# Optimization experiments

Measured on AMD Instinct MI355X. Metric: run time of the kernel, lower is better.

Reference implementation:

```python
"""Hybrid decoder trunk: DEPTH layers, each with a macaron pair of half-step SwiGLU FFNs around one parallel-branch token-mixing sub-layer.

The token-mixing sub-layer runs four causal mixers side by side on the same normalised input:
  A: forgetting attention (FoX), 4 heads.
  B: short gated convolution (LFM2 style, width 3).
  C: Conformer convolution module (GLU, depthwise width 31, LayerNorm, swish).
  D: sliding-window GQA, window 128, with attention sinks and a T5 relative bias.
All four take their inputs from one combined input projection. Each branch is projected to D_MODEL, gated per channel by a sigmoid, summed, and passed through one output projection.
Every sub-layer uses sandwich RMSNorm. A per-layer input embedding is added after the second FFN.

Inputs:
  x: (BATCH, SEQ, D_MODEL)
  p: (DEPTH, BATCH, SEQ, 256)
Output: (BATCH, SEQ, D_MODEL)
"""
import math
import jax, jax.numpy as jnp
from jax import lax

D_MODEL = 1024
BATCH = 32
SEQ = 2048
DEPTH = 4

HEAD_DIM = 64
A_HEADS = 4
A_WIDTH = A_HEADS * HEAD_DIM
B_WIDTH = 256
SHORT_CONV = 3
C_WIDTH = 256
CONF_CONV = 31
D_Q_HEADS = 8
D_KV_HEADS = 2
D_GROUP = D_Q_HEADS // D_KV_HEADS
D_WIDTH = D_Q_HEADS * HEAD_DIM
D_KV_WIDTH = D_KV_HEADS * HEAD_DIM
WINDOW = 128
Q_BLOCK = 128
N_BRANCH = 4
REL_BUCKETS = 32
REL_MAX_DIST = 128
PLE_DIM = 256
D_FF = 2816
EPS = 1e-6
NEG_INF = -1e30

A_QKV_END = 3 * A_WIDTH
A_F_END = A_QKV_END + A_HEADS
B_END = A_F_END + 3 * B_WIDTH
C_END = B_END + 2 * C_WIDTH
D_END = C_END + D_WIDTH + 2 * D_KV_WIDTH
N_IN = D_END + N_BRANCH * D_MODEL


def rms_norm(x, g):
    xf = x.astype(jnp.float32)
    y = xf * lax.rsqrt(jnp.mean(xf * xf, axis=-1, keepdims=True) + EPS)
    return (y * g.astype(jnp.float32)).astype(x.dtype)


def layer_norm(x, g, b):
    xf = x.astype(jnp.float32)
    mu = jnp.mean(xf, axis=-1, keepdims=True)
    xc = xf - mu
    y = xc * lax.rsqrt(jnp.mean(xc * xc, axis=-1, keepdims=True) + EPS)
    return (y * g.astype(jnp.float32) + b.astype(jnp.float32)).astype(x.dtype)


def swiglu_ffn(x, w_gu, w_down):
    gate, up = jnp.split(x @ w_gu, 2, axis=-1)
    return (jax.nn.silu(gate) * up) @ w_down


def causal_depthwise_conv(x, w):
    K, C = w.shape
    return lax.conv_general_dilated(
        x, w[:, None, :].astype(x.dtype), window_strides=(1,), padding=[(K - 1, 0)],
        dimension_numbers=('NWC', 'WIO', 'NWC'), feature_group_count=C)


def t5_causal_bucket(dist):
    max_exact = REL_BUCKETS // 2
    large = max_exact + (jnp.log(jnp.maximum(dist, 1).astype(jnp.float32) / max_exact)
                         / math.log(REL_MAX_DIST / max_exact)
                         * (REL_BUCKETS - max_exact)).astype(jnp.int32)
    large = jnp.minimum(large, REL_BUCKETS - 1)
    return jnp.where(dist < max_exact, dist, large)


def forgetting_attention(q, k, v, log_f):
    S, d = q.shape[1], q.shape[3]
    c = jnp.transpose(jnp.cumsum(log_f, axis=1), (0, 2, 1))
    scale = d ** -0.5
    outs = []
    for blk in range(S // Q_BLOCK):
        q0 = blk * Q_BLOCK
        end = q0 + Q_BLOCK
        s = jnp.einsum('bqhd,bkhd->bhqk', q[:, q0:end], k[:, :end]).astype(jnp.float32) * scale
        decay = c[:, :, q0:end, None] - c[:, :, None, :end]
        causal = (q0 + jnp.arange(Q_BLOCK))[:, None] >= jnp.arange(end)[None, :]
        s = jnp.where(causal, s + decay, NEG_INF)
        pr = jax.nn.softmax(s, axis=-1).astype(v.dtype)
        outs.append(jnp.einsum('bhqk,bkhd->bqhd', pr, v[:, :end]))
    return jnp.concatenate(outs, axis=1)


def sliding_window_attention(q, k, v, sinks, band_bias):
    Bn, S, _, d = q.shape
    nb = S // Q_BLOCK
    qb = q.reshape(Bn, nb, Q_BLOCK, D_KV_HEADS, D_GROUP, d)

    def band(t):
        tb = t.reshape(Bn, nb, Q_BLOCK, D_KV_HEADS, d)
        prev = jnp.concatenate([jnp.zeros_like(tb[:, :1]), tb[:, :-1]], axis=1)
        return jnp.concatenate([prev, tb], axis=2)

    kb, vb = band(k), band(v)
    s = jnp.einsum('bnqkgd,bnskd->bnkgqs', qb, kb).astype(jnp.float32) * d ** -0.5
    s = s + band_bias.reshape(D_KV_HEADS, D_GROUP, Q_BLOCK, 2 * Q_BLOCK)
    kj = jnp.arange(2 * Q_BLOCK)[None, :]
    dist = jnp.arange(Q_BLOCK)[:, None] + Q_BLOCK - kj
    in_window = (dist >= 0) & (dist < WINDOW)
    key_pos = jnp.arange(nb)[:, None] * Q_BLOCK - Q_BLOCK + kj
    valid = in_window[None] & (key_pos >= 0)[:, None, :]
    s = jnp.where(valid[None, :, None, None], s, NEG_INF)
    sink = sinks.astype(jnp.float32).reshape(1, 1, D_KV_HEADS, D_GROUP, 1, 1)
    m = jnp.maximum(jnp.max(s, axis=-1, keepdims=True), sink)
    e = jnp.exp(s - m)
    pr = (e / (jnp.sum(e, axis=-1, keepdims=True) + jnp.exp(sink - m))).astype(v.dtype)
    out = jnp.einsum('bnkgqs,bnskd->bnqkgd', pr, vb)
    return out.reshape(Bn, S, D_Q_HEADS * d)


def setup_inputs(seed: int = 0) -> dict:
    key = jax.random.key(seed)
    ks = iter(jax.random.split(key, 48))

    def nrm(shape, scale):
        return scale * jax.random.normal(next(ks), shape, jnp.float32)

    def gain(shape):
        return 1.0 + nrm(shape, 0.05)

    D, F = D_MODEL, D_FF
    return {
        'x': nrm((BATCH, SEQ, D), 1.0),
        'p': nrm((DEPTH, BATCH, SEQ, PLE_DIM), 1.0),
        'ffn1_norm_pre': gain((DEPTH, D)),
        'ffn1_w_gu': nrm((DEPTH, D, 2 * F), D ** -0.5),
        'ffn1_w_down': nrm((DEPTH, F, D), F ** -0.5),
        'ffn1_norm_post': gain((DEPTH, D)),
        'mix_norm_pre': gain((DEPTH, D)),
        'w_in': nrm((DEPTH, D, N_IN), D ** -0.5),
        'b_forget': 3.0 + nrm((DEPTH, A_HEADS), 1.0),
        'b_gate': nrm((DEPTH, N_BRANCH * D), 0.1),
        'conv_short': nrm((DEPTH, SHORT_CONV, B_WIDTH), SHORT_CONV ** -0.5),
        'conv_dw': nrm((DEPTH, CONF_CONV, C_WIDTH), CONF_CONV ** -0.5),
        'conv_dw_bias': nrm((DEPTH, C_WIDTH), 0.02),
        'conv_ln_gain': gain((DEPTH, C_WIDTH)),
        'conv_ln_bias': nrm((DEPTH, C_WIDTH), 0.02),
        'attn_sinks': nrm((DEPTH, D_Q_HEADS), 0.5),
        'rel_bias': nrm((REL_BUCKETS, D_Q_HEADS), 0.5),
        'w_br_a': nrm((DEPTH, A_WIDTH, D), A_WIDTH ** -0.5),
        'w_br_b': nrm((DEPTH, B_WIDTH, D), B_WIDTH ** -0.5),
        'w_br_c': nrm((DEPTH, C_WIDTH, D), C_WIDTH ** -0.5),
        'w_br_d': nrm((DEPTH, D_WIDTH, D), D_WIDTH ** -0.5),
        'w_o': nrm((DEPTH, D, D), D ** -0.5),
        'mix_norm_post': gain((DEPTH, D)),
        'ffn2_norm_pre': gain((DEPTH, D)),
        'ffn2_w_gu': nrm((DEPTH, D, 2 * F), D ** -0.5),
        'ffn2_w_down': nrm((DEPTH, F, D), F ** -0.5),
        'ffn2_norm_post': gain((DEPTH, D)),
        'ple_norm_gate': gain((DEPTH, D)),
        'w_ple_gate': nrm((DEPTH, D, D), D ** -0.5),
        'w_ple': nrm((DEPTH, PLE_DIM, D), PLE_DIM ** -0.5),
        'ple_norm_post': gain((DEPTH, D)),
    }


def reference(x, p, ffn1_norm_pre, ffn1_w_gu, ffn1_w_down, ffn1_norm_post,
              mix_norm_pre, w_in, b_forget, b_gate, conv_short, conv_dw, conv_dw_bias,
              conv_ln_gain, conv_ln_bias, attn_sinks, rel_bias,
              w_br_a, w_br_b, w_br_c, w_br_d, w_o, mix_norm_post,
              ffn2_norm_pre, ffn2_w_gu, ffn2_w_down, ffn2_norm_post,
              ple_norm_gate, w_ple_gate, w_ple, ple_norm_post):
    Bn, S, _ = x.shape
    band_dist = jnp.maximum(jnp.arange(Q_BLOCK)[:, None] + Q_BLOCK - jnp.arange(2 * Q_BLOCK)[None, :], 0)
    band_bias = jnp.transpose(rel_bias[t5_causal_bucket(band_dist)], (2, 0, 1)).astype(jnp.float32)

    h = x
    for i in range(DEPTH):
        f1 = swiglu_ffn(rms_norm(h, ffn1_norm_pre[i]), ffn1_w_gu[i], ffn1_w_down[i])
        h = h + 0.5 * rms_norm(f1, ffn1_norm_post[i])

        u = rms_norm(h, mix_norm_pre[i])
        proj = u @ w_in[i]
        a_qkv = proj[..., :A_QKV_END]
        a_f = proj[..., A_QKV_END:A_F_END]
        b_in = proj[..., A_F_END:B_END]
        c_in = proj[..., B_END:C_END]
        d_qkv = proj[..., C_END:D_END]
        gates = proj[..., D_END:]

        qa, ka, va = [t.reshape(Bn, S, A_HEADS, HEAD_DIM) for t in jnp.split(a_qkv, 3, axis=-1)]
        log_f = jax.nn.log_sigmoid(a_f.astype(jnp.float32) + b_forget[i].astype(jnp.float32))
        ya = forgetting_attention(qa, ka, va, log_f).reshape(Bn, S, A_WIDTH)

        bg, cg, xb = jnp.split(b_in, 3, axis=-1)
        yb = bg * causal_depthwise_conv(cg * xb, conv_short[i])

        glu = c_in[..., :C_WIDTH] * jax.nn.sigmoid(c_in[..., C_WIDTH:])
        yc = causal_depthwise_conv(glu, conv_dw[i]) + conv_dw_bias[i]
        yc = jax.nn.silu(layer_norm(yc, conv_ln_gain[i], conv_ln_bias[i]))

        qd = d_qkv[..., :D_WIDTH].reshape(Bn, S, D_Q_HEADS, HEAD_DIM)
        kd = d_qkv[..., D_WIDTH:D_WIDTH + D_KV_WIDTH].reshape(Bn, S, D_KV_HEADS, HEAD_DIM)
        vd = d_qkv[..., D_WIDTH + D_KV_WIDTH:].reshape(Bn, S, D_KV_HEADS, HEAD_DIM)
        yd = sliding_window_attention(qd, kd, vd, attn_sinks[i], band_bias)

        g = jax.nn.sigmoid(gates + b_gate[i]).reshape(Bn, S, N_BRANCH, D_MODEL)
        merged = (g[..., 0, :] * (ya @ w_br_a[i]) + g[..., 1, :] * (yb @ w_br_b[i])
                  + g[..., 2, :] * (yc @ w_br_c[i]) + g[..., 3, :] * (yd @ w_br_d[i]))
        h = h + rms_norm(merged @ w_o[i], mix_norm_post[i])

        f2 = swiglu_ffn(rms_norm(h, ffn2_norm_pre[i]), ffn2_w_gu[i], ffn2_w_down[i])
        h = h + 0.5 * rms_norm(f2, ffn2_norm_post[i])

        pg = jax.nn.sigmoid(rms_norm(h, ple_norm_gate[i]) @ w_ple_gate[i])
        h = h + pg * rms_norm(p[i] @ w_ple[i], ple_norm_post[i])
    return h
```

## Files before the change

### kernel.hip

```cpp
#include <hip/hip_runtime.h>
#include <hip/hip_cooperative_groups.h>
#include <cstdio>
#include <cstdint>
#include <cmath>
namespace cg = cooperative_groups;

#ifndef MK_ONE_LAUNCH
#define MK_ONE_LAUNCH 1
#endif
namespace pg8 {
#define PG8_LAS __attribute__((address_space(3)))
typedef unsigned short bf16_t;
typedef short bf16x8 __attribute__((ext_vector_type(8)));
typedef float f32x4 __attribute__((ext_vector_type(4)));
typedef unsigned u32x4 __attribute__((ext_vector_type(4)));
constexpr int BM = 256, BK = 64, HALF = 128, HTB = HALF * BK * 2  , STAGE_BYTES = 8 * HTB, NXCD = 8, WGM = 8;

__host__ __device__ __forceinline__ int lds_byte(int r, int c) { const int st = (r >> 4) * 2 + (c >> 5), rr = r & 15, cc = c & 31, ob = rr * 64 + cc * 2; return st * 1024 + (ob ^ (((ob >> 9) & 1) << 5)); }
__host__ __device__ __forceinline__ void stage_rc(int b, int& R, int& C) { const int st = b / 1024, sb = b % 1024, swz = sb ^ (((sb >> 9) & 1) << 5); R = (st >> 1) * 16 + swz / 64; C = (st & 1) * 32 + (swz % 64) / 2; }
__host__ __device__ __forceinline__ int perm32(int rho) { const int n = rho >> 4, i = rho & 15; return 8 * (i >> 2) + 4 * n + (i & 3); }

struct Unit { int pm, pn; };
struct Gemm { const bf16_t* A; const bf16_t* Bt; int M, N, K; };

struct StaticOrder {
    int nM, nN, nwg, G, c;
    __host__ __device__ void init(int M, int N, int G_, int c_) { nM = M / BM; nN = N / BM; nwg = nM * nN; G = G_; c = c_; }
    __host__ __device__ bool next(int i, Unit& u) const {
        const long L = (long)i * G + c; if (L >= nwg) return false;
        int wgid = (int)L; { const int q = nwg / NXCD, r = nwg % NXCD, xcd = wgid % NXCD, off = wgid / NXCD; wgid = (xcd < r ? xcd * (q + 1) : r * (q + 1) + (xcd - r) * q) + off; }
        const int nig = WGM * nN, gid = wgid / nig, fm = gid * WGM, gsz = (nM - fm) < WGM ? (nM - fm) : WGM;
        u.pm = fm + ((wgid % nig) % gsz); u.pn = (wgid % nig) / gsz; return true;
    }
    __device__ __forceinline__ void a_ready(const Unit&) const {}
    __device__ __forceinline__ void done(const Unit&) const {}
};

__device__ __forceinline__ unsigned cvt_pk_bf16(float lo, float hi) { unsigned r; asm volatile("v_cvt_pk_bf16_f32 %0, %1, %2" : "=v"(r) : "v"(lo), "v"(hi)); return r; }
typedef float f32x2 __attribute__((ext_vector_type(2)));

__device__ __forceinline__ float bf2f(unsigned short v) { return __uint_as_float(((unsigned)v) << 16); }
__device__ __forceinline__ float bflo(unsigned w) { return __uint_as_float(w << 16); }
__device__ __forceinline__ float bfhi(unsigned w) { return __uint_as_float(w & 0xffff0000u); }
__device__ __forceinline__ float sigmoid_f(float x) { return __builtin_amdgcn_rcpf(1.0f + __builtin_amdgcn_exp2f(-1.4426950408889634f * x)); }

struct EpiSwiglu {
    static constexpr bool PERM = true, AFTER_DRAIN = false, HOOK = false;
    bf16_t* O; int ldc;
    __device__ __forceinline__ void operator()(const f32x4 (&acc)[2][2][4][2], const Unit& u, int wr, int wc, int fr, int fq) const {
        const int row0 = u.pm * BM + wr * 64 + fr, col0 = u.pn * HALF + wc * 32 + 8 * fq;
#pragma unroll
        for (int ai = 0; ai < 2; ++ai)
#pragma unroll
            for (int m = 0; m < 4; ++m) {
                bf16_t* rowp = O + (size_t)(row0 + ai * HALF + m * 16) * ldc + col0;
                float v[8];
#pragma unroll
                for (int n = 0; n < 2; ++n)
#pragma unroll
                    for (int e = 0; e < 4; ++e) { const float g = acc[ai][0][m][n][e], up = acc[ai][1][m][n][e]; v[4 * n + e] = g * sigmoid_f(g) * up; }
                u32x4 w; w.x = cvt_pk_bf16(v[0], v[1]); w.y = cvt_pk_bf16(v[2], v[3]); w.z = cvt_pk_bf16(v[4], v[5]); w.w = cvt_pk_bf16(v[6], v[7]);
                __builtin_nontemporal_store(w, (u32x4*)rowp);
            }
    }
};
struct EpiF32 {
    static constexpr bool PERM = false, AFTER_DRAIN = false, HOOK = false;
    float* O; int ldc;
    __device__ __forceinline__ void operator()(const f32x4 (&acc)[2][2][4][2], const Unit& u, int wr, int wc, int fr, int fq) const {
        const int row0 = u.pm * BM + wr * 64 + fr, col0 = u.pn * BM + wc * 32 + 4 * fq;
#pragma unroll
        for (int ai = 0; ai < 2; ++ai)
#pragma unroll
            for (int m = 0; m < 4; ++m) {
                float* rowp = O + (size_t)(row0 + ai * HALF + m * 16) * ldc + col0;
#pragma unroll
                for (int bj = 0; bj < 2; ++bj)
#pragma unroll
                    for (int n = 0; n < 2; ++n) *(f32x4*)(rowp + bj * HALF + n * 16) = acc[ai][bj][m][n];
            }
    }
};
struct EpiBf16 {
    static constexpr bool PERM = true, AFTER_DRAIN = false, HOOK = false;
    bf16_t* O; int ldc;
    __device__ __forceinline__ void operator()(const f32x4 (&acc)[2][2][4][2], const Unit& u, int wr, int wc, int fr, int fq) const {
        const int row0 = u.pm * BM + wr * 64 + fr, col0 = u.pn * BM + wc * 32 + 8 * fq;
#pragma unroll
        for (int ai = 0; ai < 2; ++ai)
#pragma unroll
            for (int m = 0; m < 4; ++m) {
                bf16_t* rowp = O + (size_t)(row0 + ai * HALF + m * 16) * ldc + col0;
#pragma unroll
                for (int bj = 0; bj < 2; ++bj) {
                    const f32x4 v0 = acc[ai][bj][m][0], v1 = acc[ai][bj][m][1];
                    u32x4 w; w.x = cvt_pk_bf16(v0[0], v0[1]); w.y = cvt_pk_bf16(v0[2], v0[3]); w.z = cvt_pk_bf16(v1[0], v1[1]); w.w = cvt_pk_bf16(v1[2], v1[3]);
                    *(u32x4*)(rowp + bj * HALF) = w;
                }
            }
    }
};
struct EpiProj {
    static constexpr bool PERM = true, AFTER_DRAIN = false, HOOK = false;
    bf16_t* O; int ldc; const float* bgate; float qscale;
    __device__ __forceinline__ void operator()(const f32x4 (&acc)[2][2][4][2], const Unit& u, int wr, int wc, int fr, int fq) const {
        const int row0 = u.pm * BM + wr * 64 + fr, col0 = u.pn * BM + wc * 32 + 8 * fq;
        const bool isgate = u.pn >= 11; const float sc = (u.pn == 0 || u.pn == 8 || u.pn == 9) ? qscale : 1.0f;
        f32x4 bv[2][2];
#pragma unroll
        for (int bj = 0; bj < 2; ++bj)
#pragma unroll
            for (int n = 0; n < 2; ++n) bv[bj][n] = isgate ? *(const f32x4*)(bgate + (col0 - 2816) + bj * HALF + 4 * n) : (f32x4){0.f, 0.f, 0.f, 0.f};
#pragma unroll
        for (int ai = 0; ai < 2; ++ai)
#pragma unroll
            for (int m = 0; m < 4; ++m) {
                bf16_t* rowp = O + (size_t)(row0 + ai * HALF + m * 16) * ldc + col0;
#pragma unroll
                for (int bj = 0; bj < 2; ++bj) {
                    f32x4 v0 = acc[ai][bj][m][0], v1 = acc[ai][bj][m][1];
                    if (isgate) {
                        v0 = v0 + bv[bj][0]; v1 = v1 + bv[bj][1];
#pragma unroll
                        for (int e = 0; e < 4; ++e) { v0[e] = fmaxf(sigmoid_f(v0[e]), 1e-6f); v1[e] = fmaxf(sigmoid_f(v1[e]), 1e-6f); }
                    } else { v0 = v0 * sc; v1 = v1 * sc; }
                    u32x4 w; w.x = cvt_pk_bf16(v0[0], v0[1]); w.y = cvt_pk_bf16(v0[2], v0[3]); w.z = cvt_pk_bf16(v1[0], v1[1]); w.w = cvt_pk_bf16(v1[2], v1[3]);
                    __builtin_nontemporal_store(w, (u32x4*)(rowp + bj * HALF));
                }
            }
    }
};
struct EpiMerge {
    static constexpr bool PERM = true, AFTER_DRAIN = false, HOOK = true;
    bf16_t* O; int ldc; const bf16_t* G; int ldg;
    __device__ __forceinline__ void hook(f32x4 (&acc)[2][2][4][2], const Unit& u, int br, int wr, int wc, int fr, int fq) const {
        const int row0 = u.pm * BM + wr * 64 + fr, col0 = u.pn * BM + wc * 32 + 8 * fq;
#pragma unroll
        for (int ai = 0; ai < 2; ++ai) {
            u32x4 gc[4][2], gq[4][2];
#pragma unroll
            for (int m = 0; m < 4; ++m) {
                const bf16_t* gp = G + (size_t)(row0 + ai * HALF + m * 16) * ldg + col0 + 1024 * br;
#pragma unroll
                for (int bj = 0; bj < 2; ++bj) { gc[m][bj] = *(const u32x4*)(gp + bj * HALF); gq[m][bj] = *(const u32x4*)(gp + bj * HALF - 1024); }
            }
#pragma unroll
            for (int m = 0; m < 4; ++m)
#pragma unroll
                for (int bj = 0; bj < 2; ++bj) {
                    const u32x4 c = gc[m][bj], q = gq[m][bj];
                    f32x4 r0, r1;
                    r0[0] = bflo(q.x) * __builtin_amdgcn_rcpf(bflo(c.x)); r0[1] = bfhi(q.x) * __builtin_amdgcn_rcpf(bfhi(c.x));
                    r0[2] = bflo(q.y) * __builtin_amdgcn_rcpf(bflo(c.y)); r0[3] = bfhi(q.y) * __builtin_amdgcn_rcpf(bfhi(c.y));
                    r1[0] = bflo(q.z) * __builtin_amdgcn_rcpf(bflo(c.z)); r1[1] = bfhi(q.z) * __builtin_amdgcn_rcpf(bfhi(c.z));
                    r1[2] = bflo(q.w) * __builtin_amdgcn_rcpf(bflo(c.w)); r1[3] = bfhi(q.w) * __builtin_amdgcn_rcpf(bfhi(c.w));
                    acc[ai][bj][m][0] = acc[ai][bj][m][0] * r0; acc[ai][bj][m][1] = acc[ai][bj][m][1] * r1;
                }
            asm volatile("" ::: "memory");
        }
    }
    __device__ __forceinline__ void operator()(const f32x4 (&acc)[2][2][4][2], const Unit& u, int wr, int wc, int fr, int fq) const {
        const int row0 = u.pm * BM + wr * 64 + fr, col0 = u.pn * BM + wc * 32 + 8 * fq;
#pragma unroll
        for (int ai = 0; ai < 2; ++ai) {
            u32x4 gc[4][2];
#pragma unroll
            for (int m = 0; m < 4; ++m)
#pragma unroll
                for (int bj = 0; bj < 2; ++bj) gc[m][bj] = *(const u32x4*)(G + (size_t)(row0 + ai * HALF + m * 16) * ldg + col0 + 3072 + bj * HALF);
#pragma unroll
            for (int m = 0; m < 4; ++m) {
                bf16_t* rowp = O + (size_t)(row0 + ai * HALF + m * 16) * ldc + col0;
#pragma unroll
                for (int bj = 0; bj < 2; ++bj) {
                    const u32x4 c = gc[m][bj];
                    const f32x4 a0 = acc[ai][bj][m][0], a1 = acc[ai][bj][m][1];
                    u32x4 w; w.x = cvt_pk_bf16(a0[0] * bflo(c.x), a0[1] * bfhi(c.x)); w.y = cvt_pk_bf16(a0[2] * bflo(c.y), a0[3] * bfhi(c.y));
                    w.z = cvt_pk_bf16(a1[0] * bflo(c.z), a1[1] * bfhi(c.z)); w.w = cvt_pk_bf16(a1[2] * bflo(c.w), a1[3] * bfhi(c.w));
                    *(u32x4*)(rowp + bj * HALF) = w;
                }
            }
            asm volatile("" ::: "memory");
        }
    }
};
template <class Epi, class Sched, bool ALIGN_EPI = false, bool SP2 = false>
__device__ __forceinline__ void gemm_phase(PG8_LAS unsigned char* lds, const Gemm g, const Sched& S, const Epi& E) {
    int tid_ = threadIdx.x; asm volatile("" : "+v"(tid_));
    const int tid = tid_, wid = __builtin_amdgcn_readfirstlane(tid >> 6), lane = tid & 63, wr = wid >> 2, wc = wid & 3, fr = lane & 15, fq = lane >> 4;
    const int K = g.K, nt = K / BK;
    unsigned voffA[2], voffB[2];
#pragma unroll
    for (int i = 0; i < 2; ++i) { int R, C; stage_rc(tid * 16 + i * 8192, R, C); const int Rb = Epi::PERM ? ((R & ~31) + perm32(R & 31)) : R;
        voffA[i] = (unsigned)(R * K + C) * 2u; voffB[i] = (unsigned)(Rb * K + C) * 2u; }
    const size_t kstep = (size_t)(BK * 2);
    const size_t hstep = (size_t)HALF * K * 2;
    const size_t tstep = 2 * hstep;
    const unsigned ldsw = (unsigned)wid * 1024u;
    const int aoff = lds_byte(wr * 64 + fr, fq * 8), boff = lds_byte(wc * 32 + fr, fq * 8);
#define PG8_SA(b, h) (((b) * 2 + (h)) * HTB)
#define PG8_SB(b, h) ((4 + (b) * 2 + (h)) * HTB)
#define PG8_STAGE(bufoff, gbase, voff) do { _Pragma("unroll") for (int _i = 0; _i < 2; ++_i) \
        __builtin_amdgcn_global_load_lds((const unsigned*)((const char*)(gbase) + (voff)[_i]), (PG8_LAS unsigned*)(lds + (bufoff) + ldsw + _i * 8192), 16, 0, 0); } while (0)
#define PG8_LDA(dst, b, h) do { _Pragma("unroll") for (int m = 0; m < 4; ++m) _Pragma("unroll") for (int k = 0; k < 2; ++k) dst[m][k] = *(const PG8_LAS bf16x8*)(lds + PG8_SA(b, h) + aoff + m * 2048 + k * 1024); } while (0)
#define PG8_LDB(dst, b, h) do { _Pragma("unroll") for (int n = 0; n < 2; ++n) _Pragma("unroll") for (int k = 0; k < 2; ++k) dst[n][k] = *(const PG8_LAS bf16x8*)(lds + PG8_SB(b, h) + boff + n * 2048 + k * 1024); } while (0)
#define PG8_MMA(ai, bj, At, Bt) do { __builtin_amdgcn_s_setprio(1); _Pragma("unroll") for (int m = 0; m < 4; ++m) _Pragma("unroll") for (int n = 0; n < 2; ++n) _Pragma("unroll") for (int k = 0; k < 2; ++k) \
        acc[ai][bj][m][n] = __builtin_amdgcn_mfma_f32_16x16x32_bf16(Bt[n][k], At[m][k], acc[ai][bj][m][n], 0, 0, 0); __builtin_amdgcn_s_setprio(0); } while (0)
#define PG8_WAIT_V(n) asm volatile("s_waitcnt vmcnt(" #n ")" ::: "memory")
#define PG8_WAIT_L(n) asm volatile("s_waitcnt lgkmcnt(" #n ")" ::: "memory")
#define PG8_BAR __builtin_amdgcn_s_barrier()
#define PG8_SCHED __builtin_amdgcn_sched_barrier(0)
    Unit cur, nxt; int ui = 0;
// ... 83 lines not shown
#undef PG8_SB
#undef PG8_STAGE
#undef PG8_LDA
#undef PG8_LDB
#undef PG8_MMA
#undef PG8_WAIT_V
#undef PG8_WAIT_L
#undef PG8_BAR
#undef PG8_SCHED
}
}

#define LAS __attribute__((address_space(3)))
typedef unsigned short bf16_t;
typedef short bf16x8 __attribute__((ext_vector_type(8)));
typedef float f32x4 __attribute__((ext_vector_type(4)));
typedef float f32x16 __attribute__((ext_vector_type(16)));
typedef unsigned u32x4 __attribute__((ext_vector_type(4)));
typedef unsigned u32x2 __attribute__((ext_vector_type(2)));
using pg8::bflo; using pg8::bfhi; using pg8::sigmoid_f; using pg8::cvt_pk_bf16;

constexpr int DM = 1024, NB = 32, SEQ = 2048, DEPTH = 4, M = NB * SEQ, FF = 2816, NIN = 6916, NPROJ = 6912, PLE = 256, YW = 1280;
constexpr int MH = M / 2;
constexpr float EPS = 1e-6f, LOG2E = 1.4426950408889634f, QSCALE = 0.125f * 1.4426950408889634f, NEGBIG = -1e30f;
constexpr int NWAVES = 8, NTHREADS = 512;
constexpr int LDS_BYTES = 147456;
constexpr int PH_PER_LAYER = 17, N_PHASES = PH_PER_LAYER * DEPTH;

constexpr size_t MiB = 1u << 20;
constexpr size_t WS_W = 1 * MiB, WS_CTL_BAR = 16384, CTL_ZERO_BYTES = 65536;
constexpr size_t W_GU1 = WS_W, W_D1 = W_GU1 + (size_t)2 * FF * DM * 2, W_IN = W_D1 + (size_t)DM * FF * 2, W_BR = W_IN + (size_t)NPROJ * DM * 2, W_O = W_BR + (size_t)DM * YW * 2,
                 W_GU2 = W_O + (size_t)DM * DM * 2, W_D2 = W_GU2 + (size_t)2 * FF * DM * 2, W_PG = W_D2 + (size_t)DM * FF * 2, W_PLE = W_PG + (size_t)DM * DM * 2, W_AF = W_PLE + (size_t)DM * PLE * 2, W_END = W_AF + 16384;
static_assert(W_END <= 58 * MiB, "weights region");
constexpr size_t WS_U = 64 * MiB, WS_HID = 192 * MiB, WS_F = 544 * MiB, WS_PROJ = 192 * MiB, WS_YCAT = 624 * MiB, WS_MERGED = 800 * MiB, WS_LOGF = 928 * MiB, WS_CUM = 929 * MiB, WS_PBF = 930 * MiB, WS_F2 = 192 * MiB, WS_WB = 962 * MiB, WS_NEED = 1020 * MiB;
static_assert(WS_PROJ + (size_t)MH * NPROJ * 2 <= WS_YCAT && WS_YCAT + (size_t)M * YW * 2 <= WS_MERGED && WS_MERGED + (size_t)M * DM * 2 <= WS_LOGF && WS_HID + (size_t)M * FF * 2 <= WS_F && WS_F + (size_t)M * DM * 4 <= WS_MERGED && WS_PBF + (size_t)M * PLE * 2 <= WS_NEED && WS_F2 + (size_t)M * DM * 4 <= WS_F, "ws map");

#define CAS __attribute__((address_space(4)))
struct Args { const float* in[31]; float* out; unsigned char* ws; int ph_lo, ph_hi; unsigned char bucket[128]; };

template <int CTRL> __device__ __forceinline__ float dpp_f(float v) { return __builtin_bit_cast(float, __builtin_amdgcn_update_dpp(0, __builtin_bit_cast(int, v), CTRL, 0xf, 0xf, false)); }
__device__ __forceinline__ float wave_sum(float v) {
    v += dpp_f<0xB1>(v);
    v += dpp_f<0x4E>(v);
    v += dpp_f<0x141>(v);
    v += dpp_f<0x140>(v);
    const int b = __builtin_bit_cast(int, v);
    const float r0 = __builtin_bit_cast(float, __builtin_amdgcn_readlane(b, 0)), r1 = __builtin_bit_cast(float, __builtin_amdgcn_readlane(b, 16));
    const float r2 = __builtin_bit_cast(float, __builtin_amdgcn_readlane(b, 32)), r3 = __builtin_bit_cast(float, __builtin_amdgcn_readlane(b, 48));
    return (r0 + r1) + (r2 + r3);
}
__device__ __forceinline__ unsigned f2bf(float f) { unsigned u = __builtin_bit_cast(unsigned, f); return (u + 0x7fffu + ((u >> 16) & 1u)) >> 16; }
__device__ __forceinline__ unsigned pk2(float lo, float hi) { return f2bf(lo) | (f2bf(hi) << 16); }

__device__ __forceinline__ void transpose_item(const float* W, int ldn, int k0, int src_col0, bf16_t* WT, int ldk, int dst_row0, int dst_k0, LAS float* scr, int lane) {
#pragma unroll 16
    for (int i = 0; i < 32; ++i) { const int kk = 2 * i + (lane >> 5); scr[kk * 33 + (lane & 31)] = W[(size_t)(k0 + kk) * ldn + src_col0 + (lane & 31)]; }
    asm volatile("s_waitcnt lgkmcnt(0)" ::: "memory");
    const int c = lane & 7;
#pragma unroll
    for (int j = 0; j < 4; ++j) { const int n = (lane >> 3) + 8 * j; const LAS float* s = scr + (8 * c) * 33 + n;
        u32x4 o; o.x = pk2(s[0 * 33], s[1 * 33]); o.y = pk2(s[2 * 33], s[3 * 33]); o.z = pk2(s[4 * 33], s[5 * 33]); o.w = pk2(s[6 * 33], s[7 * 33]);
        *(u32x4*)(WT + (size_t)(dst_row0 + n) * ldk + dst_k0 + 8 * c) = o; }
    asm volatile("s_waitcnt lgkmcnt(0)" ::: "memory");
}
__device__ __forceinline__ void transpose_matrix_item(const float* W, int K, int ldn, int Ndst, int mode, bf16_t* WT, int ldk, int dst_k0, LAS float* scr, int item, int lane) {
    const int nnb = Ndst / 32, kb = item / nnb, nb = item % nnb, n0 = nb * 32;
    int src;
    if (mode == 1) { const int t = n0 >> 8, r = n0 & 255; src = (r < 128) ? (128 * t + r) : (FF + 128 * t + (r - 128)); }
    else if (mode == 2) src = n0 + (n0 >= 768 ? 4 : 0);
    else src = n0;
    transpose_item(W, ldn, kb * 64, src, WT, ldk, n0, dst_k0 + kb * 64, scr, lane);
}
__device__ __forceinline__ void wconv_phase(const CAS Args* a, int L, int part, LAS unsigned char* lds, int gw, int NGW, int wave, int lane) {
    LAS float* scr = (LAS float*)(lds + wave * 16384);
    unsigned char* ws = a->ws + ((L & 1) ? WS_WB - WS_W : 0);
    const float* gu1 = a->in[3] + (size_t)L * DM * 2 * FF; const float* d1 = a->in[4] + (size_t)L * FF * DM; const float* win = a->in[7] + (size_t)L * DM * NIN;
    const float* bra = a->in[17] + (size_t)L * 256 * DM; const float* brb = a->in[18] + (size_t)L * 256 * DM; const float* brc = a->in[19] + (size_t)L * 256 * DM; const float* brd = a->in[20] + (size_t)L * 512 * DM;
    const float* wo = a->in[21] + (size_t)L * DM * DM; const float* gu2 = a->in[24] + (size_t)L * DM * 2 * FF; const float* d2 = a->in[25] + (size_t)L * FF * DM;
    const float* wpg = a->in[28] + (size_t)L * DM * DM; const float* wple = a->in[29] + (size_t)L * PLE * DM;
    constexpr int I_GU = (DM / 64) * (2 * FF / 32), I_D = (FF / 64) * (DM / 32), I_IN = (DM / 64) * (NPROJ / 32), I_BR = (256 / 64) * (DM / 32), I_BRD = (512 / 64) * (DM / 32), I_SQ = (DM / 64) * (DM / 32), I_PLE = (PLE / 64) * (DM / 32);
    constexpr int NITEMS = 2 * I_GU + 2 * I_D + I_IN + 3 * I_BR + I_BRD + 2 * I_SQ + I_PLE;
    const int it_lo = (part == 1) ? NITEMS / 2 : 0, it_hi = (part == 0) ? NITEMS / 2 : NITEMS;
    for (int it = it_lo + gw; it < it_hi; it += NGW) {
        int r = it;
        if (r < I_GU) { transpose_matrix_item(gu1, DM, 2 * FF, 2 * FF, 1, (bf16_t*)(ws + W_GU1), DM, 0, scr, r, lane); continue; } r -= I_GU;
        if (r < I_GU) { transpose_matrix_item(gu2, DM, 2 * FF, 2 * FF, 1, (bf16_t*)(ws + W_GU2), DM, 0, scr, r, lane); continue; } r -= I_GU;
        if (r < I_D) { transpose_matrix_item(d1, FF, DM, DM, 0, (bf16_t*)(ws + W_D1), FF, 0, scr, r, lane); continue; } r -= I_D;
        if (r < I_D) { transpose_matrix_item(d2, FF, DM, DM, 0, (bf16_t*)(ws + W_D2), FF, 0, scr, r, lane); continue; } r -= I_D;
        if (r < I_IN) { transpose_matrix_item(win, DM, NIN, NPROJ, 2, (bf16_t*)(ws + W_IN), DM, 0, scr, r, lane); continue; } r -= I_IN;
        if (r < I_BR) { transpose_matrix_item(bra, 256, DM, DM, 0, (bf16_t*)(ws + W_BR), YW, 0, scr, r, lane); continue; } r -= I_BR;
        if (r < I_BR) { transpose_matrix_item(brb, 256, DM, DM, 0, (bf16_t*)(ws + W_BR), YW, 256, scr, r, lane); continue; } r -= I_BR;
        if (r < I_BR) { transpose_matrix_item(brc, 256, DM, DM, 0, (bf16_t*)(ws + W_BR), YW, 512, scr, r, lane); continue; } r -= I_BR;
        if (r < I_BRD) { transpose_matrix_item(brd, 512, DM, DM, 0, (bf16_t*)(ws + W_BR), YW, 768, scr, r, lane); continue; } r -= I_BRD;
        if (r < I_SQ) { transpose_matrix_item(wo, DM, DM, DM, 0, (bf16_t*)(ws + W_O), DM, 0, scr, r, lane); continue; } r -= I_SQ;
        if (r < I_SQ) { transpose_matrix_item(wpg, DM, DM, DM, 0, (bf16_t*)(ws + W_PG), DM, 0, scr, r, lane); continue; } r -= I_SQ;
        transpose_matrix_item(wple, PLE, DM, DM, 0, (bf16_t*)(ws + W_PLE), PLE, 0, scr, r, lane);
    }
    float* af = (float*)(ws + W_AF);
    if (part != 1) for (int i = gw * 64 + lane; i < DM * 4; i += NGW * 64) af[i] = win[(size_t)(i >> 2) * NIN + 768 + (i & 3)];
}

__device__ __forceinline__ float log_sigmoid_f(float x) { return fminf(x, 0.f) - log1pf(expf(-fabsf(x))); }
typedef _Float16 h16x2 __attribute__((ext_vector_type(2)));
__device__ __forceinline__ unsigned pkh(float a, float b) { h16x2 v; v.x = (_Float16)a; v.y = (_Float16)b; return __builtin_bit_cast(unsigned, v); }
__device__ __forceinline__ float hlo(unsigned w) { return (float)__builtin_bit_cast(h16x2, w).x; }
__device__ __forceinline__ float hhi(unsigned w) { return (float)__builtin_bit_cast(h16x2, w).y; }
struct RowArgs { const float* hin32; const unsigned short* hin16; float* hout32; unsigned short* hout16; const bf16_t* F; const bf16_t* F2; const float* gpost; float scale; const float* gnext; bf16_t* U; const float* AF; const float* bforget; float* LOGF; const float* p; bf16_t* Pbf; };
struct RowRaw { f32x4 v32[2][2]; u32x4 v16[2]; u32x4 f[2]; u32x4 e[2]; f32x4 p; };
__device__ __forceinline__ void row_load(const RowArgs& R, int m, int lane, RowRaw& q) {
    const size_t off = (size_t)m * DM + 8 * lane;
    if (R.hin32) {
#pragma unroll
        for (int j = 0; j < 2; ++j) { q.v32[j][0] = __builtin_nontemporal_load((const f32x4*)(R.hin32 + off + 512 * j)); q.v32[j][1] = __builtin_nontemporal_load((const f32x4*)(R.hin32 + off + 512 * j + 4)); }
    } else {
#pragma unroll
        for (int j = 0; j < 2; ++j) q.v16[j] = __builtin_nontemporal_load((const u32x4*)(R.hin16 + off + 512 * j));
    }
    if (R.F) {
#pragma unroll
        for (int j = 0; j < 2; ++j) q.f[j] = __builtin_nontemporal_load((const u32x4*)(R.F + off + 512 * j));
    }
    if (R.F2) {
#pragma unroll
// ... 55 lines not shown
    }
    if (R.gnext) {
        float ss = 0.f;
#pragma unroll
        for (int j = 0; j < 2; ++j)
#pragma unroll
            for (int c = 0; c < 8; ++c) ss += v[j][c] * v[j][c];
        const float r2 = 1.0f / sqrtf(wave_sum(ss) * (1.0f / DM) + EPS);
        float un[2][8];
#pragma unroll
        for (int j = 0; j < 2; ++j) {
#pragma unroll
            for (int c = 0; c < 8; ++c) un[j][c] = (v[j][c] * r2) * gn[j][c];
            u32x4 w; w.x = pk2(un[j][0], un[j][1]); w.y = pk2(un[j][2], un[j][3]); w.z = pk2(un[j][4], un[j][5]); w.w = pk2(un[j][6], un[j][7]);
            *(u32x4*)(R.U + off + 512 * j) = w;
        }
        if (R.AF) {
            f32x4 acc = {0.f, 0.f, 0.f, 0.f};
#pragma unroll
            for (int j = 0; j < 2; ++j)
#pragma unroll
                for (int c = 0; c < 8; ++c) acc = acc + un[j][c] * *(const f32x4*)(R.AF + (size_t)(8 * lane + 512 * j + c) * 4);
            acc[0] = wave_sum(acc[0]); acc[1] = wave_sum(acc[1]); acc[2] = wave_sum(acc[2]); acc[3] = wave_sum(acc[3]);
            if (lane == 0) { f32x4 o; o[0] = log_sigmoid_f(acc[0] + bf[0]); o[1] = log_sigmoid_f(acc[1] + bf[1]); o[2] = log_sigmoid_f(acc[2] + bf[2]); o[3] = log_sigmoid_f(acc[3] + bf[3]); *(f32x4*)(R.LOGF + (size_t)m * 4) = o; }
        }
    }
    if (R.p) { u32x2 w; w.x = pk2(q.p[0], q.p[1]); w.y = pk2(q.p[2], q.p[3]); *(u32x2*)(R.Pbf + (size_t)m * PLE + 4 * lane) = w; }
}
__device__ __forceinline__ void row_pass(const RowArgs& R, int gw, int NGW, int lane) {
    float gp[2][8], gn[2][8];
#pragma unroll
    for (int j = 0; j < 2; ++j)
#pragma unroll
        for (int h = 0; h < 2; ++h) {
            const f32x4 a = R.gpost ? *(const f32x4*)(R.gpost + 8 * lane + 512 * j + 4 * h) : (f32x4){0.f, 0.f, 0.f, 0.f};
            const f32x4 b = R.gnext ? *(const f32x4*)(R.gnext + 8 * lane + 512 * j + 4 * h) : (f32x4){0.f, 0.f, 0.f, 0.f};
#pragma unroll
            for (int e = 0; e < 4; ++e) { gp[j][4 * h + e] = a[e]; gn[j][4 * h + e] = b[e]; }
        }
    const f32x4 bf = R.AF ? *(const f32x4*)R.bforget : (f32x4){0.f, 0.f, 0.f, 0.f};
    RowRaw qa, qb;
    if (gw < M) row_load(R, gw, lane, qa);
    for (int m = gw; m < M; m += 2 * NGW) {
        const int m1 = m + NGW, m2 = m + 2 * NGW;
        if (m1 < M) row_load(R, m1, lane, qb);
        row_process(R, m, lane, qa, gp, gn, bf);
        if (m2 < M) row_load(R, m2, lane, qa);
        if (m1 < M) row_process(R, m1, lane, qb, gp, gn, bf);
    }
}
__device__ __forceinline__ void cumsum_seq(const float* LOGF, float* CUM, int seq, int lane) {
    const int b = seq >> 2, h = seq & 3; const size_t base = ((size_t)b * SEQ + 32 * lane) * 4 + h;
    float s = 0.f;
#pragma unroll
    for (int i = 0; i < 32; ++i) s += LOGF[base + 4 * i];
    float incl = s;
#pragma unroll
    for (int o = 1; o < 64; o <<= 1) { const float n = __shfl_up(incl, o); if (lane >= o) incl += n; }
    float run = incl - s;
#pragma unroll
    for (int i = 0; i < 32; ++i) { run += LOGF[base + 4 * i]; CUM[base + 4 * i] = run * LOG2E; }
}

__device__ __forceinline__ int crow(int r, int hi) { return (r & 3) + 8 * (r >> 2) + 4 * hi; }
__device__ __forceinline__ int kvperm(int kv) { return (kv & 0x33) | (((kv >> 2) & 1) << 3) | (((kv >> 3) & 1) << 2); }
constexpr int KROW = 144;
template <int TYPE>
__device__ __forceinline__ void attn_tile(f32x16 (&o)[2], float& m, float& l, const bf16x8 (&qr)[4], const LAS unsigned char* Kt, const LAS unsigned char* VTt, int vt_stride,
                                          int kv0, int qpos, float cq, const LAS float* ckv, const LAS float* biasT, bool domask, int r32, int hi) {
    f32x16 p0, p1;
#pragma unroll
    for (int r = 0; r < 16; ++r) { p0[r] = 0.f; p1[r] = 0.f; }
    const LAS unsigned char* kp = Kt + r32 * KROW + 16 * hi;
#pragma unroll
    for (int d0 = 0; d0 < 4; ++d0) {
        const bf16x8 a0 = *(const LAS bf16x8*)(kp + 32 * d0), a1 = *(const LAS bf16x8*)(kp + 32 * KROW + 32 * d0);
        p0 = __builtin_amdgcn_mfma_f32_32x32x16_bf16(a0, qr[d0], p0, 0, 0, 0);
        p1 = __builtin_amdgcn_mfma_f32_32x32x16_bf16(a1, qr[d0], p1, 0, 0, 0);
    }
    if (TYPE == 0) {
#pragma unroll
        for (int g = 0; g < 4; ++g) {
            const f32x4 c0 = *(const LAS f32x4*)(ckv + 8 * g + 4 * hi), c1 = *(const LAS f32x4*)(ckv + 32 + 8 * g + 4 * hi);
#pragma unroll
            for (int e = 0; e < 4; ++e) { p0[4 * g + e] += cq - c0[e]; p1[4 * g + e] += cq - c1[e]; }
        }
        if (domask) {
#pragma unroll
            for (int r = 0; r < 16; ++r) { const int kv = kv0 + crow(r, hi); if (kv > qpos) p0[r] = NEGBIG; if (kv + 32 > qpos) p1[r] = NEGBIG; }
        }
    } else {
#pragma unroll
        for (int r = 0; r < 16; ++r) {
            const int d0 = qpos - (kv0 + crow(r, hi)), d1 = d0 - 32;
            const float b0 = biasT[d0 & 127], b1 = biasT[d1 & 127];
            p0[r] = ((unsigned)d0 < 128u) ? p0[r] + b0 : NEGBIG; p1[r] = ((unsigned)d1 < 128u) ? p1[r] + b1 : NEGBIG;
        }
    }
    float mx = fmaxf(p0[0], p1[0]);
#pragma unroll
    for (int r = 1; r < 16; ++r) mx = fmaxf(mx, fmaxf(p0[r], p1[r]));
    { const auto rr = __builtin_amdgcn_permlane32_swap(__float_as_uint(mx), __float_as_uint(mx), false, false); mx = fmaxf(__uint_as_float(rr[0]), __uint_as_float(rr[1])); }
    const float m_old = m, mn = fmaxf(m, mx), alpha = __builtin_amdgcn_exp2f(m - mn); m = mn;
    float s = 0.f;
#pragma unroll
    for (int r = 0; r < 16; ++r) { p0[r] = __builtin_amdgcn_exp2f(p0[r] - mn); p1[r] = __builtin_amdgcn_exp2f(p1[r] - mn); s += p0[r] + p1[r]; }
    l = l * alpha + s;
    if (__any(mn > m_old)) {
#pragma unroll
        for (int r = 0; r < 16; ++r) { o[0][r] *= alpha; o[1][r] *= alpha; }
    }
    bf16x8 pf[4];
    { u32x4 w;
      w.x = cvt_pk_bf16(p0[0], p0[1]); w.y = cvt_pk_bf16(p0[2], p0[3]); w.z = cvt_pk_bf16(p0[4], p0[5]); w.w = cvt_pk_bf16(p0[6], p0[7]); pf[0] = __builtin_bit_cast(bf16x8, w);
      w.x = cvt_pk_bf16(p0[8], p0[9]); w.y = cvt_pk_bf16(p0[10], p0[11]); w.z = cvt_pk_bf16(p0[12], p0[13]); w.w = cvt_pk_bf16(p0[14], p0[15]); pf[1] = __builtin_bit_cast(bf16x8, w);
      w.x = cvt_pk_bf16(p1[0], p1[1]); w.y = cvt_pk_bf16(p1[2], p1[3]); w.z = cvt_pk_bf16(p1[4], p1[5]); w.w = cvt_pk_bf16(p1[6], p1[7]); pf[2] = __builtin_bit_cast(bf16x8, w);
      w.x = cvt_pk_bf16(p1[8], p1[9]); w.y = cvt_pk_bf16(p1[10], p1[11]); w.z = cvt_pk_bf16(p1[12], p1[13]); w.w = cvt_pk_bf16(p1[14], p1[15]); pf[3] = __builtin_bit_cast(bf16x8, w); }
#pragma unroll
    for (int db = 0; db < 2; ++db) {
        const LAS unsigned char* vp = VTt + (32 * db + r32) * vt_stride + 16 * hi;
#pragma unroll
        for (int j = 0; j < 4; ++j) { const bf16x8 a = *(const LAS bf16x8*)(vp + 32 * j); o[db] = __builtin_amdgcn_mfma_f32_32x32x16_bf16(a, pf[j], o[db], 0, 0, 0); }
    }
}
__device__ __forceinline__ void attn_store(const f32x16 (&o)[2], float l, bf16_t* dst  , int hi) {
    float lt; { const auto rr = __builtin_amdgcn_permlane32_swap(__float_as_uint(l), __float_as_uint(l), false, false); lt = __uint_as_float(rr[0]) + __uint_as_float(rr[1]); }
    const float inv = 1.0f / lt;
#pragma unroll
    for (int db = 0; db < 2; ++db)
#pragma unroll
        for (int g = 0; g < 4; ++g) { u32x2 w; w.x = cvt_pk_bf16(o[db][4 * g] * inv, o[db][4 * g + 1] * inv); w.y = cvt_pk_bf16(o[db][4 * g + 2] * inv, o[db][4 * g + 3] * inv);
            *(u32x2*)(dst + 32 * db + 8 * g + 4 * hi) = w; }
}

constexpr int AVS = 272, A_K = 0, A_VT = 128 * KROW, A_C = A_VT + 64 * AVS, ABUF = A_C + 512;
__device__ __forceinline__ void attnA_unit(LAS unsigned char* lds, const bf16_t* PROJ, const float* CUM, bf16_t* YCAT, int bg, int bl, int h, int qb, int tid, int wave, int lane) {
    const int r32 = lane & 31, hi = lane >> 5, NS = 2 * (qb + 1), q0w = 256 * qb + 32 * wave, qpos = q0w + r32;
    const size_t prow = (size_t)bl * SEQ, grow = (size_t)bg * SEQ;
    bf16x8 qr[4];
    { const bf16_t* qp = PROJ + (prow + qpos) * NPROJ + 64 * h + 8 * hi;
#pragma unroll
      for (int d0 = 0; d0 < 4; ++d0) qr[d0] = *(const bf16x8*)(qp + 16 * d0); }
    const float cq = CUM[(grow + qpos) * 4 + h];
    const int lrow = tid >> 3, lch = tid & 7;
    const bf16_t* kg = PROJ + (prow + lrow) * NPROJ + 256 + 64 * h + 8 * lch;
    const bf16_t* vg = PROJ + (prow + 2 * lane) * NPROJ + 512 + 64 * h + 8 * wave;
    const float* cgp = CUM + (grow + (tid & 127)) * 4 + h;
    const int kst = A_K + lrow * KROW + lch * 16;
    const int vpos = 64 * ((2 * lane) >> 6) + kvperm((2 * lane) & 63), vst = A_VT + (8 * wave) * AVS + vpos * 2;
    u32x4 k0, k1, va, vb; float creg = 0.f;
#define A_LOAD(st) do { const size_t ro = (size_t)(st) * 128 * NPROJ; k0 = *(const u32x4*)(kg + ro); k1 = *(const u32x4*)(kg + ro + (size_t)64 * NPROJ); \
        va = *(const u32x4*)(vg + ro); vb = *(const u32x4*)(vg + ro + NPROJ); if (tid < 128) creg = cgp[(size_t)(st) * 128 * 4]; } while (0)
#define A_STORE(buf) do { LAS unsigned char* bb = lds + (buf) * ABUF; *(LAS u32x4*)(bb + kst) = k0; *(LAS u32x4*)(bb + kst + 64 * KROW) = k1; \
        LAS unsigned* vv = (LAS unsigned*)(bb + vst); \
        vv[0 * (AVS / 4)] = (va.x & 0xffffu) | (vb.x << 16); vv[1 * (AVS / 4)] = (va.x >> 16) | (vb.x & 0xffff0000u); \
        vv[2 * (AVS / 4)] = (va.y & 0xffffu) | (vb.y << 16); vv[3 * (AVS / 4)] = (va.y >> 16) | (vb.y & 0xffff0000u); \
        vv[4 * (AVS / 4)] = (va.z & 0xffffu) | (vb.z << 16); vv[5 * (AVS / 4)] = (va.z >> 16) | (vb.z & 0xffff0000u); \
        vv[6 * (AVS / 4)] = (va.w & 0xffffu) | (vb.w << 16); vv[7 * (AVS / 4)] = (va.w >> 16) | (vb.w & 0xffff0000u); \
        if (tid < 128) *(LAS float*)(bb + A_C + 4 * tid) = creg; } while (0)
    f32x16 o[2];
#pragma unroll
    for (int r = 0; r < 16; ++r) { o[0][r] = 0.f; o[1][r] = 0.f; }
    float m = NEGBIG, l = 0.f;
    A_LOAD(0); A_STORE(0); __syncthreads();
    for (int st = 0; st < NS; ++st) {
        if (st + 1 < NS) A_LOAD(st + 1);
        const LAS unsigned char* bb = lds + (st & 1) * ABUF;
#pragma unroll
        for (int sub = 0; sub < 2; ++sub) {
            const int t = 2 * st + sub;
            if (64 * t <= q0w + 31)
                attn_tile<0>(o, m, l, qr, bb + A_K + sub * 64 * KROW, bb + A_VT + sub * 128, AVS, 64 * t, qpos, cq, (const LAS float*)(bb + A_C) + 64 * sub, (const LAS float*)0, 64 * t + 63 > q0w, r32, hi);
        }
        if (st + 1 < NS) A_STORE((st + 1) & 1);
        __syncthreads();
    }
#undef A_LOAD
#undef A_STORE
    attn_store(o, l, YCAT + (grow + qpos) * YW + 64 * h, hi);
}
// ... 315 lines not shown
```

Before: 18.08 ms.

## Precompute branch gate ratios in projection epilogue and simplify merge hook

The projection epilogue for the gate columns now computes the sigmoid gates and writes the consecutive-branch ratios (g0/g1, g1/g2, g2/g3, g3) directly. The weight transpose permutes the gate columns so each thread holds all four branch gates for its outputs. The merge hook then loads one precomputed ratio per element instead of two gate values plus reciprocals, which halves its gate reads and removes the divisions. The change also swaps nontemporal stores for plain stores, replaces permlane32_swap with shfl_xor in attention, and reduces unroll factors in the transpose and cumsum loops. The shfl_xor reduction likely costs more than permlane, and ratios rounded to bf16 may shift numerics slightly.

```diff
diff --git a/kernel.hip b/kernel.hip
--- a/kernel.hip
+++ b/kernel.hip
@@ -14,6 +14,7 @@
 typedef short bf16x8 __attribute__((ext_vector_type(8)));
 typedef float f32x4 __attribute__((ext_vector_type(4)));
 typedef unsigned u32x4 __attribute__((ext_vector_type(4)));
+typedef unsigned u32x2 __attribute__((ext_vector_type(2)));
 constexpr int BM = 256, BK = 64, HALF = 128, HTB = HALF * BK * 2  , STAGE_BYTES = 8 * HTB, NXCD = 8, WGM = 8;
 
 __host__ __device__ __forceinline__ int lds_byte(int r, int c) { const int st = (r >> 4) * 2 + (c >> 5), rr = r & 15, cc = c & 31, ob = rr * 64 + cc * 2; return st * 1024 + (ob ^ (((ob >> 9) & 1) << 5)); }
@@ -60,7 +61,7 @@
 #pragma unroll
                     for (int e = 0; e < 4; ++e) { const float g = acc[ai][0][m][n][e], up = acc[ai][1][m][n][e]; v[4 * n + e] = g * sigmoid_f(g) * up; }
                 u32x4 w; w.x = cvt_pk_bf16(v[0], v[1]); w.y = cvt_pk_bf16(v[2], v[3]); w.z = cvt_pk_bf16(v[4], v[5]); w.w = cvt_pk_bf16(v[6], v[7]);
-                __builtin_nontemporal_store(w, (u32x4*)rowp);
+                *(u32x4*)rowp = w;
             }
     }
 };
@@ -104,30 +105,45 @@
     static constexpr bool PERM = true, AFTER_DRAIN = false, HOOK = false;
     bf16_t* O; int ldc; const float* bgate; float qscale;
     __device__ __forceinline__ void operator()(const f32x4 (&acc)[2][2][4][2], const Unit& u, int wr, int wc, int fr, int fq) const {
-        const int row0 = u.pm * BM + wr * 64 + fr, col0 = u.pn * BM + wc * 32 + 8 * fq;
-        const bool isgate = u.pn >= 11; const float sc = (u.pn == 0 || u.pn == 8 || u.pn == 9) ? qscale : 1.0f;
-        f32x4 bv[2][2];
-#pragma unroll
-        for (int bj = 0; bj < 2; ++bj)
-#pragma unroll
-            for (int n = 0; n < 2; ++n) bv[bj][n] = isgate ? *(const f32x4*)(bgate + (col0 - 2816) + bj * HALF + 4 * n) : (f32x4){0.f, 0.f, 0.f, 0.f};
-#pragma unroll
-        for (int ai = 0; ai < 2; ++ai)
-#pragma unroll
-            for (int m = 0; m < 4; ++m) {
-                bf16_t* rowp = O + (size_t)(row0 + ai * HALF + m * 16) * ldc + col0;
-#pragma unroll
-                for (int bj = 0; bj < 2; ++bj) {
-                    f32x4 v0 = acc[ai][bj][m][0], v1 = acc[ai][bj][m][1];
-                    if (isgate) {
-                        v0 = v0 + bv[bj][0]; v1 = v1 + bv[bj][1];
-#pragma unroll
-                        for (int e = 0; e < 4; ++e) { v0[e] = fmaxf(sigmoid_f(v0[e]), 1e-6f); v1[e] = fmaxf(sigmoid_f(v1[e]), 1e-6f); }
-                    } else { v0 = v0 * sc; v1 = v1 * sc; }
-                    u32x4 w; w.x = cvt_pk_bf16(v0[0], v0[1]); w.y = cvt_pk_bf16(v0[2], v0[3]); w.z = cvt_pk_bf16(v1[0], v1[1]); w.w = cvt_pk_bf16(v1[2], v1[3]);
-                    __builtin_nontemporal_store(w, (u32x4*)(rowp + bj * HALF));
+        const int row0 = u.pm * BM + wr * 64 + fr;
+        if (u.pn >= 11) {
+            const int oc = 64 * (u.pn - 11) + 16 * wc + 4 * fq;
+            f32x4 bv[4];
+#pragma unroll
+            for (int k = 0; k < 4; ++k) bv[k] = *(const f32x4*)(bgate + 1024 * k + oc);
+#pragma unroll
+            for (int ai = 0; ai < 2; ++ai)
+#pragma unroll
+                for (int m = 0; m < 4; ++m) {
+                    bf16_t* rowp = O + (size_t)(row0 + ai * HALF + m * 16) * ldc + 2816 + oc;
+                    f32x4 g0 = acc[ai][0][m][0] + bv[0], g1 = acc[ai][0][m][1] + bv[1], g2 = acc[ai][1][m][0] + bv[2], g3 = acc[ai][1][m][1] + bv[3], r1, r2, r3;
+#pragma unroll
+                    for (int e = 0; e < 4; ++e) {
+                        g0[e] = fmaxf(sigmoid_f(g0[e]), 1e-6f); g1[e] = fmaxf(sigmoid_f(g1[e]), 1e-6f); g2[e] = fmaxf(sigmoid_f(g2[e]), 1e-6f); g3[e] = fmaxf(sigmoid_f(g3[e]), 1e-6f);
+                        r1[e] = g0[e] * __builtin_amdgcn_rcpf(g1[e]); r2[e] = g1[e] * __builtin_amdgcn_rcpf(g2[e]); r3[e] = g2[e] * __builtin_amdgcn_rcpf(g3[e]);
+                    }
+                    u32x2 w;
+                    w.x = cvt_pk_bf16(r1[0], r1[1]); w.y = cvt_pk_bf16(r1[2], r1[3]); *(u32x2*)(rowp) = w;
+                    w.x = cvt_pk_bf16(r2[0], r2[1]); w.y = cvt_pk_bf16(r2[2], r2[3]); *(u32x2*)(rowp + 1024) = w;
+                    w.x = cvt_pk_bf16(r3[0], r3[1]); w.y = cvt_pk_bf16(r3[2], r3[3]); *(u32x2*)(rowp + 2048) = w;
+                    w.x = cvt_pk_bf16(g3[0], g3[1]); w.y = cvt_pk_bf16(g3[2], g3[3]); *(u32x2*)(rowp + 3072) = w;
                 }
-            }
+        } else {
+            const int col0 = u.pn * BM + wc * 32 + 8 * fq;
+            const float sc = (u.pn == 0 || u.pn == 8 || u.pn == 9) ? qscale : 1.0f;
+#pragma unroll
+            for (int ai = 0; ai < 2; ++ai)
+#pragma unroll
+                for (int m = 0; m < 4; ++m) {
+                    bf16_t* rowp = O + (size_t)(row0 + ai * HALF + m * 16) * ldc + col0;
+#pragma unroll
+                    for (int bj = 0; bj < 2; ++bj) {
+                        const f32x4 v0 = acc[ai][bj][m][0] * sc, v1 = acc[ai][bj][m][1] * sc;
+                        u32x4 w; w.x = cvt_pk_bf16(v0[0], v0[1]); w.y = cvt_pk_bf16(v0[2], v0[3]); w.z = cvt_pk_bf16(v1[0], v1[1]); w.w = cvt_pk_bf16(v1[2], v1[3]);
+                        *(u32x4*)(rowp + bj * HALF) = w;
+                    }
+                }
+        }
     }
 };
 struct EpiMerge {
@@ -135,29 +151,26 @@
     bf16_t* O; int ldc; const bf16_t* G; int ldg;
     __device__ __forceinline__ void hook(f32x4 (&acc)[2][2][4][2], const Unit& u, int br, int wr, int wc, int fr, int fq) const {
         const int row0 = u.pm * BM + wr * 64 + fr, col0 = u.pn * BM + wc * 32 + 8 * fq;
-#pragma unroll
-        for (int ai = 0; ai < 2; ++ai) {
-            u32x4 gc[4][2], gq[4][2];
+        u32x4 rr[2][4][2];
+#pragma unroll
+        for (int ai = 0; ai < 2; ++ai)
 #pragma unroll
             for (int m = 0; m < 4; ++m) {
-                const bf16_t* gp = G + (size_t)(row0 + ai * HALF + m * 16) * ldg + col0 + 1024 * br;
-#pragma unroll
-                for (int bj = 0; bj < 2; ++bj) { gc[m][bj] = *(const u32x4*)(gp + bj * HALF); gq[m][bj] = *(const u32x4*)(gp + bj * HALF - 1024); }
-            }
+                const bf16_t* gp = G + (size_t)(row0 + ai * HALF + m * 16) * ldg + col0 + 1024 * (br - 1);
+#pragma unroll
+                for (int bj = 0; bj < 2; ++bj) rr[ai][m][bj] = __builtin_nontemporal_load((const u32x4*)(gp + bj * HALF));
+            }
+#pragma unroll
+        for (int ai = 0; ai < 2; ++ai)
 #pragma unroll
             for (int m = 0; m < 4; ++m)
 #pragma unroll
                 for (int bj = 0; bj < 2; ++bj) {
-                    const u32x4 c = gc[m][bj], q = gq[m][bj];
-                    f32x4 r0, r1;
-                    r0[0] = bflo(q.x) * __builtin_amdgcn_rcpf(bflo(c.x)); r0[1] = bfhi(q.x) * __builtin_amdgcn_rcpf(bfhi(c.x));
-                    r0[2] = bflo(q.y) * __builtin_amdgcn_rcpf(bflo(c.y)); r0[3] = bfhi(q.y) * __builtin_amdgcn_rcpf(bfhi(c.y));
-                    r1[0] = bflo(q.z) * __builtin_amdgcn_rcpf(bflo(c.z)); r1[1] = bfhi(q.z) * __builtin_amdgcn_rcpf(bfhi(c.z));
-                    r1[2] = bflo(q.w) * __builtin_amdgcn_rcpf(bflo(c.w)); r1[3] = bfhi(q.w) * __builtin_amdgcn_rcpf(bfhi(c.w));
-                    acc[ai][bj][m][0] = acc[ai][bj][m][0] * r0; acc[ai][bj][m][1] = acc[ai][bj][m][1] * r1;
+                    const u32x4 q = rr[ai][m][bj];
+                    acc[ai][bj][m][0] = acc[ai][bj][m][0] * (f32x4){bflo(q.x), bfhi(q.x), bflo(q.y), bfhi(q.y)};
+                    acc[ai][bj][m][1] = acc[ai][bj][m][1] * (f32x4){bflo(q.z), bfhi(q.z), bflo(q.w), bfhi(q.w)};
                 }
-            asm volatile("" ::: "memory");
-        }
+        asm volatile("" ::: "memory");
     }
     __device__ __forceinline__ void operator()(const f32x4 (&acc)[2][2][4][2], const Unit& u, int wr, int wc, int fr, int fq) const {
         const int row0 = u.pm * BM + wr * 64 + fr, col0 = u.pn * BM + wc * 32 + 8 * fq;
@@ -347,9 +360,9 @@
 __device__ __forceinline__ unsigned f2bf(float f) { unsigned u = __builtin_bit_cast(unsigned, f); return (u + 0x7fffu + ((u >> 16) & 1u)) >> 16; }
 __device__ __forceinline__ unsigned pk2(float lo, float hi) { return f2bf(lo) | (f2bf(hi) << 16); }
 
-__device__ __forceinline__ void transpose_item(const float* W, int ldn, int k0, int src_col0, bf16_t* WT, int ldk, int dst_row0, int dst_k0, LAS float* scr, int lane) {
-#pragma unroll 16
-    for (int i = 0; i < 32; ++i) { const int kk = 2 * i + (lane >> 5); scr[kk * 33 + (lane & 31)] = W[(size_t)(k0 + kk) * ldn + src_col0 + (lane & 31)]; }
+__device__ __forceinline__ void transpose_item(const float* W, int ldn, int k0, int srccol  , bf16_t* WT, int ldk, int dst_row0, int dst_k0, LAS float* scr, int lane) {
+#pragma unroll 8
+    for (int i = 0; i < 32; ++i) { const int kk = 2 * i + (lane >> 5); scr[kk * 33 + (lane & 31)] = W[(size_t)(k0 + kk) * ldn + srccol]; }
     asm volatile("s_waitcnt lgkmcnt(0)" ::: "memory");
     const int c = lane & 7;
 #pragma unroll
@@ -360,10 +373,16 @@
 }
 __device__ __forceinline__ void transpose_matrix_item(const float* W, int K, int ldn, int Ndst, int mode, bf16_t* WT, int ldk, int dst_k0, LAS float* scr, int item, int lane) {
     const int nnb = Ndst / 32, kb = item / nnb, nb = item % nnb, n0 = nb * 32;
-    int src;
-    if (mode == 1) { const int t = n0 >> 8, r = n0 & 255; src = (r < 128) ? (128 * t + r) : (FF + 128 * t + (r - 128)); }
-    else if (mode == 2) src = n0 + (n0 >= 768 ? 4 : 0);
-    else src = n0;
+    const int j = lane & 31; int src;
+    if (mode == 1) { const int t = n0 >> 8, r = n0 & 255; src = ((r < 128) ? (128 * t + r) : (FF + 128 * t + (r - 128))) + j; }
+    else if (mode == 2) {
+        if (n0 < 2816) src = n0 + (n0 >= 768 ? 4 : 0) + j;
+        else {
+            const int gl = n0 - 2816, T = gl >> 8, l0 = gl & 255, bj = l0 >> 7, wc = (l0 >> 5) & 3, fq = j >> 3, n = (j >> 2) & 1, e = j & 3;
+            src = 2820 + 1024 * (2 * bj + n) + 64 * T + 16 * wc + 4 * fq + e;
+        }
+    }
+    else src = n0 + j;
     transpose_item(W, ldn, kb * 64, src, WT, ldk, n0, dst_k0 + kb * 64, scr, lane);
 }
 __device__ __forceinline__ void wconv_phase(const CAS Args* a, int L, int part, LAS unsigned char* lds, int gw, int NGW, int wave, int lane) {
@@ -525,13 +544,13 @@
 __device__ __forceinline__ void cumsum_seq(const float* LOGF, float* CUM, int seq, int lane) {
     const int b = seq >> 2, h = seq & 3; const size_t base = ((size_t)b * SEQ + 32 * lane) * 4 + h;
     float s = 0.f;
-#pragma unroll
+#pragma unroll 8
     for (int i = 0; i < 32; ++i) s += LOGF[base + 4 * i];
     float incl = s;
 #pragma unroll
     for (int o = 1; o < 64; o <<= 1) { const float n = __shfl_up(incl, o); if (lane >= o) incl += n; }
     float run = incl - s;
-#pragma unroll
+#pragma unroll 8
     for (int i = 0; i < 32; ++i) { run += LOGF[base + 4 * i]; CUM[base + 4 * i] = run * LOG2E; }
 }
 
@@ -573,7 +592,7 @@
     float mx = fmaxf(p0[0], p1[0]);
 #pragma unroll
     for (int r = 1; r < 16; ++r) mx = fmaxf(mx, fmaxf(p0[r], p1[r]));
-    { const auto rr = __builtin_amdgcn_permlane32_swap(__float_as_uint(mx), __float_as_uint(mx), false, false); mx = fmaxf(__uint_as_float(rr[0]), __uint_as_float(rr[1])); }
+    mx = fmaxf(mx, __shfl_xor(mx, 32));
     const float m_old = m, mn = fmaxf(m, mx), alpha = __builtin_amdgcn_exp2f(m - mn); m = mn;
     float s = 0.f;
 #pragma unroll
@@ -597,8 +616,7 @@
     }
 }
 __device__ __forceinline__ void attn_store(const f32x16 (&o)[2], float l, bf16_t* dst  , int hi) {
-    float lt; { const auto rr = __builtin_amdgcn_permlane32_swap(__float_as_uint(l), __float_as_uint(l), false, false); lt = __uint_as_float(rr[0]) + __uint_as_float(rr[1]); }
-    const float inv = 1.0f / lt;
+    const float lt = l + __shfl_xor(l, 32), inv = 1.0f / lt;
 #pragma unroll
     for (int db = 0; db < 2; ++db)
 #pragma unroll
```

New measurement: 17.85 ms. Within noise of the previous version (-1.2%).
